# Kernel tuning notes

Measured on AMD Instinct MI355X. Metric: run time of the kernel, lower is better.

The kernel has to match this reference:

```python
"""Hybrid diffusion / flow-matching backbone: 4 layers of a parallel-head-group trunk.

Each layer: adaLN-modulated pre-RMSNorm -> ONE combined input projection whose columns are
partitioned between (A) a chunked gMLP spatial-gating mixer (4 channel groups, 128x128 position
mixing per group, bidirectional) and (B) grouped-query attention (8 q heads / 2 kv heads, QK-norm,
2-D axial rotary on the latent grid, 128-query blocks) -> concatenation over head groups -> ONE output
projection -> gated residual; then adaLN-modulated pre-RMSNorm -> squared-ReLU MLP -> gated residual.
Context tokens are an un-noised prefix through the same weights, modulated by c_ctx; context reads
only context, latent tokens attend in one softmax to all context keys plus all latent keys.

Inputs: x (BATCH, SEQ, D_MODEL), c (BATCH, D_MODEL), ctx (BATCH, CTX_LEN, D_MODEL), c_ctx (D_MODEL,),
per-layer stacked parameters. Output: latent stream (BATCH, SEQ, D_MODEL).
"""
import jax, jax.numpy as jnp
from jax import lax

D_MODEL = 1024
BATCH = 4
SEQ = 4096
DEPTH = 4

GRID_W = 64
CTX_LEN = 256
HEAD_DIM = 64
ATTN_DIM = D_MODEL // 2
N_Q_HEADS = ATTN_DIM // HEAD_DIM
N_KV_HEADS = N_Q_HEADS // 4
Q_PER_KV = N_Q_HEADS // N_KV_HEADS
KV_DIM = N_KV_HEADS * HEAD_DIM
GMLP_DIM = D_MODEL - ATTN_DIM
GMLP_GROUP_DIM = 128
N_GMLP_GROUPS = GMLP_DIM // GMLP_GROUP_DIM
CHUNK = 128
MIX_DIM = ATTN_DIM + GMLP_DIM
IN_DIM = ATTN_DIM + 2 * KV_DIM + 2 * GMLP_DIM
FF_DIM = 4 * D_MODEL
Q_BLOCK = 128
ROPE_THETA = 10000.0
EPS = 1e-6
N_MOD = 6


def rmsnorm(x, g):
    xf = x.astype(jnp.float32)
    y = xf * lax.rsqrt(jnp.mean(xf * xf, axis=-1, keepdims=True) + EPS)
    return (y * g.astype(jnp.float32)).astype(x.dtype)


def group_layernorm(v, g):
    vf = v.astype(jnp.float32)
    mu = jnp.mean(vf, axis=-1, keepdims=True)
    var = jnp.mean(jnp.square(vf - mu), axis=-1, keepdims=True)
    return ((vf - mu) * lax.rsqrt(var + EPS) * g.astype(jnp.float32)).astype(v.dtype)


def modulation(cond, w_mod, b_mod):
    m = jax.nn.silu(cond) @ w_mod + b_mod
    return m.reshape(m.shape[:-1] + (N_MOD, D_MODEL))


def modulate(h, shift, scale):
    return h * (1 + scale) + shift


def axial_rope_tables(n_lat):
    rows = n_lat // GRID_W
    row = jnp.repeat(jnp.arange(rows, dtype=jnp.float32), GRID_W)
    col = jnp.tile(jnp.arange(GRID_W, dtype=jnp.float32), rows)
    n_freq = HEAD_DIM // 4
    inv_freq = ROPE_THETA ** (-jnp.arange(n_freq, dtype=jnp.float32) / n_freq)
    ang = jnp.stack([row[:, None] * inv_freq, col[:, None] * inv_freq], axis=1)
    return jnp.cos(ang), jnp.sin(ang)


def apply_rope(x, cos, sin):
    xf = x.astype(jnp.float32).reshape(x.shape[:-1] + (2, 2, HEAD_DIM // 4))
    x1, x2 = xf[..., 0, :], xf[..., 1, :]
    out = jnp.stack([x1 * cos - x2 * sin, x2 * cos + x1 * sin], axis=-2)
    return out.reshape(x.shape).astype(x.dtype)


def q_heads(q):
    b, n, _ = q.shape
    return q.reshape(b, n, N_KV_HEADS, Q_PER_KV, HEAD_DIM).transpose(0, 2, 3, 1, 4)


def kv_heads(k):
    b, n, _ = k.shape
    return k.reshape(b, n, N_KV_HEADS, HEAD_DIM).transpose(0, 2, 1, 3)


def gqa_blocks(q, k, v):
    b, kvh, g, n, dh = q.shape
    nb = n // Q_BLOCK
    qb = jnp.moveaxis(q.reshape(b, kvh, g, nb, Q_BLOCK, dh), 3, 0)

    def one_block(qblk):
        s = jnp.einsum('bkgqd,bkmd->bkgqm', qblk, k).astype(jnp.float32)
        p = jax.nn.softmax(s, axis=-1).astype(v.dtype)
        return jnp.einsum('bkgqm,bkmd->bkgqd', p, v)

    o = lax.map(one_block, qb)
    o = jnp.moveaxis(o, 0, 3).reshape(b, kvh, g, n, dh)
    return o.transpose(0, 3, 1, 2, 4).reshape(b, n, ATTN_DIM)


def chunk_gmlp(u, vg, w_s, b_s, g_norm):
    b, n, _ = u.shape
    u = jax.nn.gelu(u)
    vg = group_layernorm(jax.nn.gelu(vg).reshape(b, n, N_GMLP_GROUPS, GMLP_GROUP_DIM),
                         g_norm.reshape(N_GMLP_GROUPS, GMLP_GROUP_DIM))
    vc = vg.reshape(b, n // CHUNK, CHUNK, N_GMLP_GROUPS, GMLP_GROUP_DIM)
    mixed = jnp.einsum('gpq,bnqgc->bnpgc', w_s, vc) + b_s.T[None, None, :, :, None]
    return u * mixed.reshape(b, n, GMLP_DIM)


def sqrelu_mlp(h, w1, w2):
    return jnp.square(jax.nn.relu(h @ w1)) @ w2


def setup_inputs(seed: int = 0) -> dict:
    key = jax.random.key(seed)
    ks = jax.random.split(key, 17)
    f32 = jnp.float32
    nrm = lambda k, shape, s: (jax.random.normal(k, shape, f32) * s)
    gain = lambda k, shape: 1.0 + 0.02 * jax.random.normal(k, shape, f32)
    return {
        "x": nrm(ks[0], (BATCH, SEQ, D_MODEL), 1.0),
        "c": nrm(ks[1], (BATCH, D_MODEL), 1.0),
        "ctx": nrm(ks[2], (BATCH, CTX_LEN, D_MODEL), 1.0),
        "c_ctx": nrm(ks[3], (D_MODEL,), 1.0),
        "w_mod": nrm(ks[4], (DEPTH, D_MODEL, N_MOD * D_MODEL), D_MODEL ** -0.5),
        "b_mod": nrm(ks[5], (DEPTH, N_MOD * D_MODEL), 0.02),
        "norm1_g": gain(ks[6], (DEPTH, D_MODEL)),
        "w_in": nrm(ks[7], (DEPTH, D_MODEL, IN_DIM), D_MODEL ** -0.5),
        "q_norm_g": gain(ks[8], (DEPTH, HEAD_DIM)),
        "k_norm_g": gain(ks[9], (DEPTH, HEAD_DIM)),
        "gmlp_norm_g": gain(ks[10], (DEPTH, GMLP_DIM)),
        "w_spatial": nrm(ks[11], (DEPTH, N_GMLP_GROUPS, CHUNK, CHUNK), CHUNK ** -0.5),
        "b_spatial": gain(ks[12], (DEPTH, N_GMLP_GROUPS, CHUNK)),
        "w_out": nrm(ks[13], (DEPTH, MIX_DIM, D_MODEL), MIX_DIM ** -0.5),
        "norm2_g": gain(ks[14], (DEPTH, D_MODEL)),
        "w_ff1": nrm(ks[15], (DEPTH, D_MODEL, FF_DIM), D_MODEL ** -0.5),
        "w_ff2": nrm(ks[16], (DEPTH, FF_DIM, D_MODEL), FF_DIM ** -0.5),
    }


def reference(x, c, ctx, c_ctx, w_mod, b_mod, norm1_g, w_in, q_norm_g, k_norm_g, gmlp_norm_g,
              w_spatial, b_spatial, w_out, norm2_g, w_ff1, w_ff2):
    n_lat = x.shape[1]
    cos, sin = axial_rope_tables(n_lat)
    q_scale = HEAD_DIM ** -0.5
    kv_lo, kv_hi = ATTN_DIM, ATTN_DIM + 2 * KV_DIM
    x_lat, x_ctx = x, ctx
    for l in range(DEPTH):
        last = l == DEPTH - 1
        m_lat = modulation(c, w_mod[l], b_mod[l])
        m_ctx = modulation(c_ctx, w_mod[l], b_mod[l])
        sh1, sc1, ga1, sh2, sc2, ga2 = [m_lat[:, i, None, :] for i in range(N_MOD)]
        csh1, csc1, cga1, csh2, csc2, cga2 = [m_ctx[None, i, None, :] for i in range(N_MOD)]

        h_lat = modulate(rmsnorm(x_lat, norm1_g[l]), sh1, sc1)
        h_ctx = modulate(rmsnorm(x_ctx, norm1_g[l]), csh1, csc1)
        z_lat = h_lat @ w_in[l]
        q_l = z_lat[..., :ATTN_DIM]
        k_l = z_lat[..., kv_lo:kv_lo + KV_DIM]
        v_l = z_lat[..., kv_lo + KV_DIM:kv_hi]
        u_l = z_lat[..., kv_hi:kv_hi + GMLP_DIM]
        g_l = z_lat[..., kv_hi + GMLP_DIM:]
        if last:
            z_ctx = h_ctx @ w_in[l][:, kv_lo:kv_hi]
            k_c, v_c = z_ctx[..., :KV_DIM], z_ctx[..., KV_DIM:]
        else:
            z_ctx = h_ctx @ w_in[l]
            q_c = z_ctx[..., :ATTN_DIM]
            k_c = z_ctx[..., kv_lo:kv_lo + KV_DIM]
            v_c = z_ctx[..., kv_lo + KV_DIM:kv_hi]
            u_c = z_ctx[..., kv_hi:kv_hi + GMLP_DIM]
            g_c = z_ctx[..., kv_hi + GMLP_DIM:]

        qh_l = apply_rope(rmsnorm(q_heads(q_l), q_norm_g[l]), cos, sin) * q_scale
        kh_l = apply_rope(rmsnorm(kv_heads(k_l), k_norm_g[l]), cos, sin)
        kh_c = rmsnorm(kv_heads(k_c), k_norm_g[l])
        vh_c = kv_heads(v_c)
        k_all = jnp.concatenate([kh_c, kh_l], axis=2)
        v_all = jnp.concatenate([vh_c, kv_heads(v_l)], axis=2)
        attn_lat = gqa_blocks(qh_l, k_all, v_all)
        gm_lat = chunk_gmlp(u_l, g_l, w_spatial[l], b_spatial[l], gmlp_norm_g[l])
        x_lat = x_lat + ga1 * (jnp.concatenate([attn_lat, gm_lat], axis=-1) @ w_out[l])
        x_lat = x_lat + ga2 * sqrelu_mlp(modulate(rmsnorm(x_lat, norm2_g[l]), sh2, sc2),
                                         w_ff1[l], w_ff2[l])

        if not last:
            qh_c = rmsnorm(q_heads(q_c), q_norm_g[l]) * q_scale
            attn_ctx = gqa_blocks(qh_c, kh_c, vh_c)
            gm_ctx = chunk_gmlp(u_c, g_c, w_spatial[l], b_spatial[l], gmlp_norm_g[l])
            x_ctx = x_ctx + cga1 * (jnp.concatenate([attn_ctx, gm_ctx], axis=-1) @ w_out[l])
            x_ctx = x_ctx + cga2 * sqrelu_mlp(modulate(rmsnorm(x_ctx, norm2_g[l]), csh2, csc2),
                                              w_ff1[l], w_ff2[l])
    return x_lat
```

## Files before the change

kernel.hip:

```cpp
#include <hip/hip_runtime.h>
#include <hip/hip_cooperative_groups.h>
#include <stdint.h>
#include <cstdio>
namespace cg = cooperative_groups;

#ifndef MK_COOP
#define MK_COOP 1
#endif

#define DI __device__ __forceinline__
#define LDSP __attribute__((address_space(3)))
typedef LDSP char* ldsp_t;
typedef unsigned short bf16_t;
typedef short bf16x8 __attribute__((ext_vector_type(8)));
typedef float f32x2 __attribute__((ext_vector_type(2)));
typedef float f32x4 __attribute__((ext_vector_type(4)));
typedef float f32x16 __attribute__((ext_vector_type(16)));
typedef unsigned u32x2 __attribute__((ext_vector_type(2)));
typedef unsigned u32x4 __attribute__((ext_vector_type(4)));
typedef __bf16 bf2_t __attribute__((ext_vector_type(2)));

constexpr int DM = 1024, NB = 4, SEQ = 4096, DEPTH = 4, CTXL = 256;
constexpr int NLAT = NB * SEQ;
constexpr int NCTX = NB * CTXL;
constexpr int NTOK = NLAT + NCTX;
constexpr int IN_DIM = 1792, FF = 4096, NKEY = CTXL + SEQ;
constexpr float EPS = 1e-6f;
constexpr float LOG2E = 1.4426950408889634f;

struct Params {
    const float *x, *c, *ctx, *c_ctx, *w_mod, *b_mod, *norm1_g, *w_in, *q_norm_g, *k_norm_g, *gmlp_norm_g, *w_spatial, *b_spatial, *w_out, *norm2_g, *w_ff1, *w_ff2;
    float* out;
    bf16_t *wt_in, *wt_out, *wt_ff1, *wt_ff2, *ws_bf;
    float *mod, *rope, *xc, *smax, *ss, *shw_in, *shw_ff1;
    bf16_t *H, *Q, *Qc, *K, *Vt, *U, *MIX, *ACT;
};

DI unsigned pk2(float a, float b) { f32x2 v = {a, b}; bf2_t r = __builtin_convertvector(v, bf2_t); return __builtin_bit_cast(unsigned, r); }
DI bf16_t f2bf(float a) { return (bf16_t)(pk2(a, 0.f) & 0xffffu); }
DI float fexp2(float x) { return __builtin_amdgcn_exp2f(x); }
DI float gelu_tanh(float x) {
    const float y = 0.7978845608028654f * (x + 0.044715f * x * x * x);
    return x / (1.f + fexp2(-2.f * LOG2E * y));
}
DI float* xrow_ptr(const Params& p, int row) { return row < NLAT ? p.out + (size_t)row * DM : p.xc + (size_t)(row - NLAT) * DM; }

DI void transpose_tile(const float* __restrict__ src, bf16_t* __restrict__ dst, int K, int N, int tk, int tn, ldsp_t smem) {
    LDSP float* t = (LDSP float*)smem;
    const int tid = threadIdx.x, k0 = tk * 64, n0 = tn * 256;
    f32x4 v[8];
#pragma unroll
    for (int i = 0; i < 8; ++i) v[i] = *(const f32x4*)(src + (size_t)(k0 + (tid >> 6) + 8 * i) * N + n0 + (tid & 63) * 4);
#pragma unroll
    for (int i = 0; i < 8; ++i) {
        const int k = (tid >> 6) + 8 * i, n4 = (tid & 63) * 4;
        t[k * 257 + n4 + 0] = v[i][0]; t[k * 257 + n4 + 1] = v[i][1]; t[k * 257 + n4 + 2] = v[i][2]; t[k * 257 + n4 + 3] = v[i][3];
    }
    __syncthreads();
#pragma unroll
    for (int j = 0; j < 4; ++j) {
        const int n = (tid >> 3) + 64 * j, k8 = (tid & 7) * 8;
        u32x4 w;
        w[0] = pk2(t[(k8 + 0) * 257 + n], t[(k8 + 1) * 257 + n]);
        w[1] = pk2(t[(k8 + 2) * 257 + n], t[(k8 + 3) * 257 + n]);
        w[2] = pk2(t[(k8 + 4) * 257 + n], t[(k8 + 5) * 257 + n]);
        w[3] = pk2(t[(k8 + 6) * 257 + n], t[(k8 + 7) * 257 + n]);
        *(u32x4*)(dst + (size_t)(n0 + n) * K + k0 + k8) = w;
    }
    __syncthreads();
}

DI void mod_unit(const Params& p, int l, int cgi, ldsp_t smem) {
    LDSP float* s = (LDSP float*)smem;
    LDSP float* red = (LDSP float*)(smem + 20480);
    const int tid = threadIdx.x;
    for (int i = tid; i < 5 * 1024; i += 512) {
        const int cnd = i >> 10, k = i & 1023;
        const float v = cnd < 4 ? p.c[cnd * 1024 + k] : p.c_ctx[k];
        s[i] = v / (1.f + fexp2(-LOG2E * v));
    }
    __syncthreads();
    const int c4 = tid & 15, ks = tid >> 4;
    f32x4 acc[5];
#pragma unroll
    for (int q = 0; q < 5; ++q) acc[q] = (f32x4){0.f, 0.f, 0.f, 0.f};
    const float* wp = p.w_mod + ((size_t)l * 1024 + ks * 32) * 6144 + cgi * 64 + c4 * 4;
#pragma unroll 8
    for (int kk = 0; kk < 32; ++kk) {
        const f32x4 w = *(const f32x4*)(wp + (size_t)kk * 6144);
        const int k = ks * 32 + kk;
#pragma unroll
        for (int q = 0; q < 5; ++q) acc[q] += w * s[q * 1024 + k];
    }
#pragma unroll
    for (int q = 0; q < 5; ++q)
#pragma unroll
        for (int j = 0; j < 4; ++j) red[(ks * 5 + q) * 64 + c4 * 4 + j] = acc[q][j];
    __syncthreads();
    if (tid < 320) {
        const int q = tid >> 6, col = tid & 63;
        float a = 0.f;
        for (int k2 = 0; k2 < 32; ++k2) a += red[(k2 * 5 + q) * 64 + col];
        const int j = cgi * 64 + col;
        p.mod[((size_t)l * 5 + q) * 6144 + j] = a + p.b_mod[(size_t)l * 6144 + j];
    }
    __syncthreads();
}

DI void phase0(const Params& p, ldsp_t smem) {
    constexpr int T_IN = 16 * 7, T_OUT = 16 * 4, T_FF1 = 16 * 16, T_FF2 = 64 * 4;
    constexpr int T_L = T_IN + T_OUT + T_FF1 + T_FF2;
    constexpr int U_T = DEPTH * T_L;
    constexpr int U_MOD = DEPTH * 96;
    constexpr int U_WS = 64;
    constexpr int U_ALL = U_MOD + U_T + U_WS + 1;
    for (int u = blockIdx.x; u < U_ALL; u += gridDim.x) {
        if (u < U_MOD) { mod_unit(p, u / 96, u % 96, smem); continue; }
        int v = u - U_MOD;
        if (v < U_T) {
            const int l = v / T_L; int r = v % T_L;
            if (r < T_IN) { transpose_tile(p.w_in + (size_t)l * DM * IN_DIM, p.wt_in + (size_t)l * IN_DIM * DM, DM, IN_DIM, r / 7, r % 7, smem); continue; }
            r -= T_IN;
            if (r < T_OUT) { transpose_tile(p.w_out + (size_t)l * DM * DM, p.wt_out + (size_t)l * DM * DM, DM, DM, r / 4, r % 4, smem); continue; }
            r -= T_OUT;
            if (r < T_FF1) { transpose_tile(p.w_ff1 + (size_t)l * DM * FF, p.wt_ff1 + (size_t)l * FF * DM, DM, FF, r / 16, r % 16, smem); continue; }
            r -= T_FF1;
            transpose_tile(p.w_ff2 + (size_t)l * FF * DM, p.wt_ff2 + (size_t)l * DM * FF, FF, DM, r / 4, r % 4, smem); continue;
        }
        v -= U_T;
        if (v < U_WS) {
            const size_t i = ((size_t)v * 512 + threadIdx.x) * 8;
            const f32x4 a = *(const f32x4*)(p.w_spatial + i), b = *(const f32x4*)(p.w_spatial + i + 4);
            u32x4 w; w[0] = pk2(a[0], a[1]); w[1] = pk2(a[2], a[3]); w[2] = pk2(b[0], b[1]); w[3] = pk2(b[2], b[3]);
            *(u32x4*)(p.ws_bf + i) = w;
            continue;
        }
        int ti = threadIdx.x;
        asm volatile("" : "+v"(ti));
        if (ti < DEPTH) {
            float mq = 0.f, mk = 0.f;
            for (int i = 0; i < 64; ++i) { mq = fmaxf(mq, fabsf(p.q_norm_g[ti * 64 + i])); mk = fmaxf(mk, fabsf(p.k_norm_g[ti * 64 + i])); }
            p.smax[ti] = 8.f * mq * mk;
        }
        for (int i = threadIdx.x; i < 1024; i += 512) {
            const int pos = i >> 4, f = i & 15;
            const float inv = fexp2(-(float)f * (13.287712379549449f / 16.f));
            const float rev = (float)pos * inv * 0.15915494309189535f;
            p.rope[i] = __builtin_amdgcn_cosf(rev);
            p.rope[1024 + i] = __builtin_amdgcn_sinf(rev);
        }
    }
}

DI void phase1(const Params& p) {
    int tid = threadIdx.x;
    asm volatile("" : "+v"(tid));
    const int lane = tid & 63, wid = tid >> 6;
    const int gw = blockIdx.x * 8 + wid, nw = gridDim.x * 8;
    for (int row = gw; row < NTOK; row += nw) {
        const float* src = row < NLAT ? p.x + (size_t)row * DM : p.ctx + (size_t)(row - NLAT) * DM;
        const int cond = row < NLAT ? (row >> 12) : 4;
        const float* mp = p.mod + ((size_t)cond) * 6144;
        f32x4 v[4];
        float ss = 0.f;
#pragma unroll
        for (int i = 0; i < 4; ++i) { v[i] = *(const f32x4*)(src + i * 256 + lane * 4); ss += v[i][0] * v[i][0] + v[i][1] * v[i][1] + v[i][2] * v[i][2] + v[i][3] * v[i][3]; }
#pragma unroll
        for (int o = 1; o < 64; o <<= 1) ss += __shfl_xor(ss, o);
        if (lane < 16) p.ss[(size_t)row * 16 + lane] = lane == 0 ? ss : 0.f;
        bf16_t* hp = p.H + (size_t)row * DM;
        float* xw = xrow_ptr(p, row);
#pragma unroll
        for (int i = 0; i < 4; ++i) {
            const int idx = i * 256 + lane * 4;
            const f32x4 gg = *(const f32x4*)(p.norm1_g + idx), sc = *(const f32x4*)(mp + DM + idx);
            f32x4 y;
#pragma unroll
// ... 24 lines not shown
                u32x4 aw;
#pragma unroll
                for (int j = 0; j < 4; ++j) {
                    float a0 = sv[2 * j], a1 = sv[2 * j + 1];
                    const unsigned hi = pk2(a0, a1);
                    if (fr >= 5) { a0 -= __uint_as_float(hi << 16); a1 -= __uint_as_float(hi & 0xffff0000u); }
                    aw[j] = fr < 5 ? hi : (fr < 10 ? pk2(a0, a1) : 0u);
                }
                acc = __builtin_amdgcn_mfma_f32_16x16x32_bf16(__builtin_bit_cast(bf16x8, aw), wv, acc, 0, 0, 0);
            }
            const float r4 = __shfl(acc[0], fr + 16);
            const float r5 = __shfl(acc[1], fr + 16), r6 = __shfl(acc[2], fr + 16), r7 = __shfl(acc[3], fr + 16);
            const float r8 = __shfl(acc[0], fr + 32), r9 = __shfl(acc[1], fr + 32);
            if (fq == 0) {
                dst[(size_t)0 * N + n0 + fr] = acc[0] + r5;
                dst[(size_t)1 * N + n0 + fr] = acc[1] + r6;
                dst[(size_t)2 * N + n0 + fr] = acc[2] + r7;
                dst[(size_t)3 * N + n0 + fr] = acc[3] + r8;
                dst[(size_t)4 * N + n0 + fr] = r4 + r9;
            }
        }
    }
}

constexpr int G_TILE_B = 256 * 64 * 2, G_STAGE_B = 2 * G_TILE_B;
DI int lds_byte2(int r, int c) {
    const int st = (r >> 4) * 2 + (c >> 5), ob = (r & 15) * 64 + (c & 31) * 2;
    return st * 1024 + (ob ^ (((ob >> 9) & 1) << 5));
}
DI void stage_rc2(int b, int& R, int& C) {
    const int st = b >> 10, sb = b & 1023, swz = sb ^ (((sb >> 9) & 1) << 5);
    R = (st >> 1) * 16 + swz / 64;
    C = (st & 1) * 32 + (swz % 64) / 2;
}
#define WAIT_V0() asm volatile("s_waitcnt vmcnt(0)" ::: "memory")

struct TileCtx { int brow, bcol, pn, wr, wc, fr, fq, wid, lane, l; };

DI void tile_coords(int L, int nM, int nN, int& pm, int& pn) {
    const int nwg = nM * nN;
    int wgid = L;
    { const int q = nwg / 8, r = nwg % 8, xcd = wgid % 8, off = wgid / 8; wgid = (xcd < r ? xcd * (q + 1) : r * (q + 1) + (xcd - r) * q) + off; }
    const int nig = 8 * nN, gid = wgid / nig, fm = gid * 8, gsz = (nM - fm) < 8 ? (nM - fm) : 8;
    pm = fm + ((wgid % nig) % gsz); pn = (wgid % nig) / gsz;
}

DI void wave_put(ldsp_t wb, int rowl, int n, int fq, u32x2 w) {
    const int chunk = n * 2 + (fq >> 1);
    *(LDSP u32x2*)(wb + rowl * 128 + ((chunk ^ (rowl & 7)) << 4) + (fq & 1) * 8) = w;
}
DI void wave_rows_store(ldsp_t wb, int lane, bf16_t* dst0, size_t ld) {
#pragma unroll
    for (int i = 0; i < 8; ++i) {
        const int row = i * 8 + (lane >> 3), ch = lane & 7;
        const u32x4 v = *(const LDSP u32x4*)(wb + row * 128 + ((ch ^ (row & 7)) << 4));
        *(u32x4*)(dst0 + (size_t)row * ld + ch * 8) = v;
    }
}

template <int EK> struct EpiResid {
    static DI void run(const f32x4 (&acc)[8][4], const TileCtx& tc, const Params& p, ldsp_t wb) {
        constexpr int GI = EK == 1 ? 2 : 5;
        const int cond = tc.brow < NLAT ? (tc.brow >> 12) : 4;
        const float* gate = p.mod + ((size_t)tc.l * 5 + cond) * 6144 + GI * DM;
        const int col0 = tc.bcol + tc.wc * 64 + tc.fq * 4;
        const bool has_next = EK == 1 || tc.l + 1 < DEPTH;
// ... 84 lines not shown
                    ss += __shfl_xor(ss, 16);
                    ss += __shfl_xor(ss, 32);
                    const float rstd = rsqrtf(ss * (1.f / 64.f) + EPS) * osc;
                    const int t = row & 4095;
#pragma unroll
                    for (int ax = 0; ax < 2; ++ax) {
                        f32x4 x1 = acc[m][2 * ax] * rstd * gv[2 * ax], x2 = acc[m][2 * ax + 1] * rstd * gv[2 * ax + 1];
                        if (lat) {
                            const int pos = ax == 0 ? (t >> 6) : (t & 63);
                            const f32x4 cs = *(const f32x4*)(p.rope + pos * 16 + fq * 4), sn = *(const f32x4*)(p.rope + 1024 + pos * 16 + fq * 4);
                            const f32x4 o1 = x1 * cs - x2 * sn, o2 = x2 * cs + x1 * sn;
                            x1 = o1; x2 = o2;
                        }
                        u32x2 w; w[0] = pk2(x1[0], x1[1]); w[1] = pk2(x1[2], x1[3]);
                        wave_put(wb, mm * 16 + fr, 2 * ax, fq, w);
                        w[0] = pk2(x2[0], x2[1]); w[1] = pk2(x2[2], x2[3]);
                        wave_put(wb, mm * 16 + fr, 2 * ax + 1, fq, w);
                    }
                }
                const int row0 = tc.brow + tc.wr * 128 + h * 64;
                bf16_t* dst0;
                if (lat) {
                    const int b = row0 >> 12, t0 = row0 & 4095;
                    dst0 = isq ? p.Q + ((size_t)(b * 8 + head) * SEQ + t0) * 64 : p.K + ((size_t)(b * 2 + head) * NKEY + CTXL + t0) * 64;
                } else {
                    const int r2 = row0 - NLAT, b = r2 >> 8, t0 = r2 & 255;
                    dst0 = isq ? p.Qc + ((size_t)(b * 8 + head) * CTXL + t0) * 64 : p.K + ((size_t)(b * 2 + head) * NKEY + t0) * 64;
                }
                wave_rows_store(wb, tc.lane, dst0, 64);
            }
        } else if (BRK == 1) {
            const int kvh = wc - 2;
#pragma unroll
            for (int m = 0; m < 8; ++m) { __builtin_amdgcn_sched_barrier(0);
                const int row = tc.brow + tc.wr * 128 + m * 16 + fr;
                int b, pos;
                if (row < NLAT) { b = row >> 12; pos = CTXL + (row & 4095); } else { const int r2 = row - NLAT; b = r2 >> 8; pos = r2 & 255; }
                const int k16 = pos & 15;
                pos = (pos & ~15) | ((((k16 >> 2) & 1) << 3) + (k16 & 3) + ((k16 >> 3) << 2));
                bf16_t* dst = p.Vt + (size_t)(b * 2 + kvh) * 64 * NKEY + pos;
#pragma unroll
                for (int n = 0; n < 4; ++n)
#pragma unroll
                    for (int j = 0; j < 4; ++j) dst[(size_t)(n * 16 + fq * 4 + j) * NKEY] = f2bf(acc[m][n][j]);
            }
        } else if (BRK == 2) {
#pragma unroll
            for (int h = 0; h < 2; ++h) {
#pragma unroll
                for (int mm = 0; mm < 4; ++mm) {
                    const int m = h * 4 + mm;
#pragma unroll
                    for (int n = 0; n < 4; ++n) {
                        u32x2 w; w[0] = pk2(gelu_tanh(acc[m][n][0]), gelu_tanh(acc[m][n][1])); w[1] = pk2(gelu_tanh(acc[m][n][2]), gelu_tanh(acc[m][n][3]));
                        wave_put(wb, mm * 16 + fr, n, fq, w);
                    }
                }
                wave_rows_store(wb, tc.lane, p.U + (size_t)(tc.brow + tc.wr * 128 + h * 64) * 1024 + (pn - 3) * 256 + wc * 64, 1024);
            }
        }
    }
};

template <int EK>
DI void gemm_stream(const Params& p, int l, const bf16_t* __restrict__ A, const bf16_t* __restrict__ Bt, int M, int N, int K, ldsp_t shm) {
    const int nM = M / 256, nN = N / 256, nwg = nM * nN;
    int L = blockIdx.x;
    if (L >= nwg) return;
#define G_SA(b) (shm + (b) * G_STAGE_B)
#define G_SB(b) (shm + (b) * G_STAGE_B + G_TILE_B)
#define G_LANE_SETUP() \
    int tid_ = threadIdx.x; \
    asm volatile("" : "+v"(tid_));    \
    const int wid = tid_ >> 6, lane = tid_ & 63, wr = wid >> 2, wc = wid & 3, fr = lane & 15, fq = lane >> 4; \
    unsigned soff[4];        \
    _Pragma("unroll") for (int i = 0; i < 4; ++i) { int sR, sC; stage_rc2(wid * 1024 + i * 8192 + lane * 16, sR, sC); soff[i] = (unsigned)(sR * K + sC) * 2u; }
#define G_STAGE(Ap, Bp, buf, kt) do { const char* ab_ = (const char*)(Ap) + (size_t)(kt) * 128; const char* bb_ = (const char*)(Bp) + (size_t)(kt) * 128; \
      _Pragma("unroll") for (int i = 0; i < 4; ++i) { \
        __builtin_amdgcn_global_load_lds((const unsigned*)(ab_ + soff[i]), (LDSP unsigned*)(G_SA(buf) + wid * 1024 + i * 8192), 16, 0, 0); \
        __builtin_amdgcn_global_load_lds((const unsigned*)(bb_ + soff[i]), (LDSP unsigned*)(G_SB(buf) + wid * 1024 + i * 8192), 16, 0, 0); } } while (0)
    const int nt = K / 64;
    int pm, pn;
    tile_coords(L, nM, nN, pm, pn);
    const bf16_t* Ab = A + (size_t)pm * 256 * K;
    const bf16_t* Bb = Bt + (size_t)pn * 256 * K;
    { G_LANE_SETUP(); (void)wr; (void)wc; (void)fr; (void)fq; G_STAGE(Ab, Bb, 0, 0); WAIT_V0(); __syncthreads(); }
    while (true) {
        G_LANE_SETUP();
        const int aoff = lds_byte2(wr * 128 + fr, fq * 8), boff = lds_byte2(wc * 64 + fr, fq * 8);
        f32x4 acc[8][4];
#pragma unroll
        for (int m = 0; m < 8; ++m)
#pragma unroll
            for (int n = 0; n < 4; ++n) acc[m][n] = (f32x4){0.f, 0.f, 0.f, 0.f};
        const int Ln = L + gridDim.x;
        const bool has_next = Ln < nwg;
        int pm2 = pm, pn2 = pn;
        if (has_next) tile_coords(Ln, nM, nN, pm2, pn2);
        const bf16_t* Ab2 = A + (size_t)pm2 * 256 * K;
        const bf16_t* Bb2 = Bt + (size_t)pn2 * 256 * K;
        for (int t = 0; t < nt; ++t) {
            const int cur = t & 1;
            if (t + 1 < nt) G_STAGE(Ab, Bb, cur ^ 1, t + 1);
            else if (has_next) G_STAGE(Ab2, Bb2, cur ^ 1, 0);
#pragma unroll
            for (int ks = 0; ks < 2; ++ks) {
                bf16x8 At[8], Bf[4];
#pragma unroll
                for (int m = 0; m < 8; ++m) At[m] = *(const LDSP bf16x8*)(G_SA(cur) + aoff + m * 2048 + ks * 1024);
#pragma unroll
                for (int n = 0; n < 4; ++n) Bf[n] = *(const LDSP bf16x8*)(G_SB(cur) + boff + n * 2048 + ks * 1024);
                __builtin_amdgcn_sched_barrier(0);
#pragma unroll
                for (int m = 0; m < 8; ++m)
#pragma unroll
                    for (int n = 0; n < 4; ++n) acc[m][n] = __builtin_amdgcn_mfma_f32_16x16x32_bf16(Bf[n], At[m], acc[m][n], 0, 0, 0);
                __builtin_amdgcn_sched_barrier(0);
            }
            WAIT_V0(); __syncthreads();
        }
        {
            int tid2 = threadIdx.x, pme = pm, pne = pn;
            asm volatile("" : "+v"(tid2), "+s"(pme), "+s"(pne));
            TileCtx tc;
            tc.wid = tid2 >> 6; tc.lane = tid2 & 63; tc.wr = tc.wid >> 2; tc.wc = tc.wid & 3; tc.fr = tc.lane & 15; tc.fq = tc.lane >> 4; tc.l = l;
            tc.brow = pme * 256; tc.bcol = pne * 256; tc.pn = pne;
            ldsp_t ex = shm + G_STAGE_B + tc.wid * 8192;
            if (EK == 0 || EK == 2) {
                const int cond = tc.brow < NLAT ? (tc.brow >> 12) : 4;
                const float* ssp = p.ss + ((size_t)(l * 2 + (EK == 0 ? 0 : 1)) * NTOK + tc.brow + tc.wr * 128 + tc.fr) * 16 + tc.fq * 4;
                const float* shw = (EK == 0 ? p.shw_in + ((size_t)l * 5 + cond) * IN_DIM : p.shw_ff1 + ((size_t)l * 5 + cond) * FF) + tc.bcol + tc.wc * 64 + tc.fq * 4;
                f32x4 shv[4];
#pragma unroll
                for (int n = 0; n < 4; ++n) shv[n] = *(const f32x4*)(shw + n * 16);
#pragma unroll
                for (int m = 0; m < 8; ++m) {
                    const f32x4 pp = *(const f32x4*)(ssp + m * 256);
                    float sq = pp[0] + pp[1] + pp[2] + pp[3];
                    sq += __shfl_xor(sq, 16);
                    sq += __shfl_xor(sq, 32);
                    const float rstd = rsqrtf(sq * (1.f / DM) + EPS);
#pragma unroll
                    for (int n = 0; n < 4; ++n) acc[m][n] = acc[m][n] * rstd + shv[n];
                }
            }
            if (EK == 0) {
                if (pne < 2) EpiIn<0>::run(acc, tc, p, ex);
                else if (pne == 2) EpiIn<1>::run(acc, tc, p, ex);
                else EpiIn<2>::run(acc, tc, p, ex);
            } else if (EK == 1) EpiResid<1>::run(acc, tc, p, ex);
            else if (EK == 2) EpiFF1::run(acc, tc, p, ex);
            else EpiResid<3>::run(acc, tc, p, ex);
        }
// ... 7 lines not shown
DI void ctx_item(const Params& p, int l, int grow, int gcol, int slot, f32x4 s0, f32x4 s1, bool lead) {
    if (EK == 2) {
        const float* pp = p.ss + ((size_t)(l * 2 + 1) * NTOK + NLAT + grow) * 16;
        const f32x4 q0 = *(const f32x4*)pp, q1 = *(const f32x4*)(pp + 4), q2 = *(const f32x4*)(pp + 8), q3 = *(const f32x4*)(pp + 12);
        const f32x4 qs = q0 + q1 + q2 + q3;
        const float rstd = rsqrtf((qs[0] + qs[1] + qs[2] + qs[3]) * (1.f / DM) + EPS);
        const float* shw = p.shw_ff1 + ((size_t)l * 5 + 4) * FF + gcol;
        const f32x4 h0 = *(const f32x4*)shw, h1 = *(const f32x4*)(shw + 4);
        s0 = s0 * rstd + h0; s1 = s1 * rstd + h1;
#pragma unroll
        for (int j = 0; j < 4; ++j) { float r0 = fmaxf(s0[j], 0.f), r1 = fmaxf(s1[j], 0.f); s0[j] = r0 * r0; s1[j] = r1 * r1; }
        u32x4 w; w[0] = pk2(s0[0], s0[1]); w[1] = pk2(s0[2], s0[3]); w[2] = pk2(s1[0], s1[1]); w[3] = pk2(s1[2], s1[3]);
        *(u32x4*)(p.ACT + (size_t)(NLAT + grow) * FF + gcol) = w;
    } else {
        const float* gate = p.mod + ((size_t)l * 5 + 4) * 6144 + (EK == 1 ? 2 : 5) * DM + gcol;
        float* xr = p.xc + (size_t)grow * DM + gcol;
        const f32x4 g0 = *(const f32x4*)gate, g1 = *(const f32x4*)(gate + 4);
        f32x4 x0 = *(const f32x4*)xr, x1 = *(const f32x4*)(xr + 4);
        x0 += g0 * s0; x1 += g1 * s1;
        *(f32x4*)xr = x0; *(f32x4*)(xr + 4) = x1;
        const int ln = EK == 1 ? l : l + 1;
        const float* gnx = (EK == 1 ? p.norm2_g : p.norm1_g) + (size_t)ln * DM + gcol;
        const float* scn = p.mod + ((size_t)ln * 5 + 4) * 6144 + (EK == 1 ? 4 : 1) * DM + gcol;
        const f32x4 a0 = *(const f32x4*)gnx * (1.f + *(const f32x4*)scn), a1 = *(const f32x4*)(gnx + 4) * (1.f + *(const f32x4*)(scn + 4));
        const f32x4 y0 = x0 * a0, y1 = x1 * a1;
        u32x4 w; w[0] = pk2(y0[0], y0[1]); w[1] = pk2(y0[2], y0[3]); w[2] = pk2(y1[0], y1[1]); w[3] = pk2(y1[2], y1[3]);
        *(u32x4*)(p.H + (size_t)(NLAT + grow) * DM + gcol) = w;
        float part = x0[0] * x0[0] + x0[1] * x0[1] + x0[2] * x0[2] + x0[3] * x0[3] + x1[0] * x1[0] + x1[1] * x1[1] + x1[2] * x1[2] + x1[3] * x1[3];
        part += __shfl_xor(part, 1); part += __shfl_xor(part, 2); part += __shfl_xor(part, 4);
        if (lead) p.ss[((size_t)(ln * 2 + (EK == 1 ? 1 : 0)) * NTOK + NLAT + grow) * 16 + slot] = part;
    }
}

template <int EK, int TS>
DI void ctx_tiles(const Params& p, int l, const bf16_t* __restrict__ A, const bf16_t* __restrict__ Bt, int N, int K, ldsp_t shm) {
    constexpr int WM = TS / 2, WN = TS / 4, MT = WM / 16, NT = WN / 16;
    constexpr int TILE_A = TS * 64 * 2, PP = TILE_A / 8192;
    const int ntn = N / TS, ntiles = (NCTX / TS) * ntn, nt = K / 64;
    for (int u = blockIdx.x; u < ntiles; u += gridDim.x) {
        const int tm = u / ntn, tn = u % ntn;
        int tid = threadIdx.x;
        asm volatile("" : "+v"(tid));
        const int wid = tid >> 6, lane = tid & 63, wr = wid >> 2, wc = wid & 3, fr = lane & 15, fq = lane >> 4;
        unsigned soff[PP];
#pragma unroll
        for (int i = 0; i < PP; ++i) { int sR, sC; stage_rc2((wid * PP + i) * 1024 + lane * 16, sR, sC); soff[i] = (unsigned)(sR * K + sC) * 2u; }
        const bf16_t* Ab = A + (size_t)tm * TS * K;
        const bf16_t* Bb = Bt + (size_t)tn * TS * K;
#define C_STAGE(buf, kt) do { const char* ab_ = (const char*)Ab + (size_t)(kt) * 128; const char* bb_ = (const char*)Bb + (size_t)(kt) * 128; \
      _Pragma("unroll") for (int i = 0; i < PP; ++i) { \
        __builtin_amdgcn_global_load_lds((const unsigned*)(ab_ + soff[i]), (LDSP unsigned*)(shm + (buf) * 2 * TILE_A + (wid * PP + i) * 1024), 16, 0, 0); \
        __builtin_amdgcn_global_load_lds((const unsigned*)(bb_ + soff[i]), (LDSP unsigned*)(shm + (buf) * 2 * TILE_A + TILE_A + (wid * PP + i) * 1024), 16, 0, 0); } } while (0)
        f32x4 acc[MT][NT];
#pragma unroll
        for (int m = 0; m < MT; ++m)
#pragma unroll
            for (int n = 0; n < NT; ++n) acc[m][n] = (f32x4){0.f, 0.f, 0.f, 0.f};
        C_STAGE(0, 0); WAIT_V0(); __syncthreads();
        for (int t = 0; t < nt; ++t) {
            const int cur = t & 1;
            if (t + 1 < nt) C_STAGE(cur ^ 1, t + 1);
            ldsp_t sa = shm + cur * 2 * TILE_A, sb = sa + TILE_A;
#pragma unroll
            for (int ks = 0; ks < 2; ++ks) {
                bf16x8 At[MT], Bf[NT];
#pragma unroll
                for (int m = 0; m < MT; ++m) At[m] = *(const LDSP bf16x8*)(sa + lds_byte2(wr * WM + m * 16 + fr, ks * 32 + fq * 8));
#pragma unroll
                for (int n = 0; n < NT; ++n) Bf[n] = *(const LDSP bf16x8*)(sb + lds_byte2(wc * WN + n * 16 + fr, ks * 32 + fq * 8));
#pragma unroll
                for (int m = 0; m < MT; ++m)
#pragma unroll
                    for (int n = 0; n < NT; ++n) acc[m][n] = __builtin_amdgcn_mfma_f32_16x16x32_bf16(Bf[n], At[m], acc[m][n], 0, 0, 0);
            }
            WAIT_V0(); __syncthreads();
        }
#pragma unroll
        for (int m = 0; m < MT; ++m)
#pragma unroll
            for (int n = 0; n < NT; ++n) {
                const int row = wr * WM + m * 16 + fr, ch = (wc * WN + n * 16 + fq * 4) >> 2;
                *(LDSP f32x4*)(shm + row * (TS * 4) + ((ch ^ (row & 15)) << 4)) = acc[m][n];
            }
        __syncthreads();
#pragma unroll
        for (int it = 0; it < (TS * TS / 8) / 512; ++it) {
            const int item = it * 512 + tid, row = item / (TS / 8), c8 = item % (TS / 8);
            const f32x4 s0 = *(const LDSP f32x4*)(shm + row * (TS * 4) + (((2 * c8) ^ (row & 15)) << 4));
            const f32x4 s1 = *(const LDSP f32x4*)(shm + row * (TS * 4) + (((2 * c8 + 1) ^ (row & 15)) << 4));
            ctx_item<EK>(p, l, tm * TS + row, tn * TS + c8 * 8, tn, s0, s1, c8 == 0);
        }
        __syncthreads();
    }
}

DI void attn_unit(const Params& p, int l, int b, int kvh, int qb, bool isctx, ldsp_t smem) {
    int tid = threadIdx.x;
    asm volatile("" : "+v"(tid));
    const int wid = tid >> 6, lane = tid & 63, r = lane & 31, hh = lane >> 5;
    const int head = kvh * 4 + (wid >> 1);
    const int t0 = qb * 64 + (wid & 1) * 32;
    const int nkeys = isctx ? CTXL : NKEY;
// ... 141 lines not shown
    const float bs = p.b_spatial[(size_t)(l * 4 + g) * 128 + prow];
    const int row = T * 128 + prow;
    const bf16_t* up = p.U + (size_t)row * 1024 + g * 128 + fq * 4;
    bf16_t* mp = p.MIX + (size_t)row * DM + 512 + g * 128 + fq * 4;
#pragma unroll
    for (int n = 0; n < 8; ++n) {
        const u32x2 uu = *(const u32x2*)(up + n * 16);
        const float u0 = __uint_as_float(uu[0] << 16), u1 = __uint_as_float(uu[0] & 0xffff0000u), u2 = __uint_as_float(uu[1] << 16), u3 = __uint_as_float(uu[1] & 0xffff0000u);
        u32x2 w; w[0] = pk2((acc[n][0] + bs) * u0, (acc[n][1] + bs) * u1); w[1] = pk2((acc[n][2] + bs) * u2, (acc[n][3] + bs) * u3);
        *(u32x2*)(mp + n * 16) = w;
    }
    __syncthreads();
}

DI void mixer_phase(const Params& p, int l, ldsp_t smem) {
    const bool last = l == DEPTH - 1;
    for (int u = blockIdx.x; u < 512; u += gridDim.x) attn_unit(p, l, (u & 7) >> 1, u & 1, u >> 3, false, smem);
    if (!last)
        for (int u = blockIdx.x; u < 32; u += gridDim.x) attn_unit(p, l, (u & 7) >> 1, u & 1, u >> 3, true, smem);
    const int nT = last ? 128 : 136;
    for (int u = blockIdx.x; u < nT * 4; u += gridDim.x) gmlp_unit(p, l, u >> 2, u & 3, smem);
}

constexpr int N_PHASES = 2 + DEPTH * 5;
DI void run_phase(const Params& p, int ph, ldsp_t smem) {
    if (ph == 0) { phase0(p, smem); return; }
    if (ph == 1) { phase1(p); return; }
    const int l = (ph - 2) / 5, k = (ph - 2) % 5;
    const bool last = l == DEPTH - 1;
    switch (k) {
        case 0: gemm_stream<0>(p, l, p.H, p.wt_in + (size_t)l * IN_DIM * DM, NTOK, IN_DIM, DM, smem); break;
        case 1: mixer_phase(p, l, smem); break;
        case 2: gemm_stream<1>(p, l, p.MIX, p.wt_out + (size_t)l * DM * DM, NLAT, DM, DM, smem);
                if (!last) ctx_tiles<1, 64>(p, l, p.MIX + (size_t)NLAT * DM, p.wt_out + (size_t)l * DM * DM, DM, DM, smem);
                break;
        case 3: gemm_stream<2>(p, l, p.H, p.wt_ff1 + (size_t)l * FF * DM, NLAT, FF, DM, smem);
                if (!last) ctx_tiles<2, 128>(p, l, p.H + (size_t)NLAT * DM, p.wt_ff1 + (size_t)l * FF * DM, FF, DM, smem);
                break;
        default: gemm_stream<3>(p, l, p.ACT, p.wt_ff2 + (size_t)l * DM * FF, NLAT, DM, FF, smem);
                if (!last) ctx_tiles<3, 64>(p, l, p.ACT + (size_t)NLAT * FF, p.wt_ff2 + (size_t)l * DM * FF, DM, FF, smem);
                break;
    }
}

template <bool COOP>
__global__ void __launch_bounds__(512) mk_kernel(Params p, int ph_lo, int ph_hi) {
    __shared__ __attribute__((aligned(1024))) char smem_raw[2 * G_STAGE_B + 8192];
    ldsp_t smem = (ldsp_t)smem_raw;
    for (int ph = ph_lo; ph < ph_hi; ++ph) {
        run_phase(p, ph, smem);
#ifdef DUP_K
        if (ph > 1 && (ph - 2) % 5 == DUP_K) { cg::this_grid().sync(); run_phase(p, ph, smem); }
#endif
        if (COOP && ph + 1 < ph_hi) cg::this_grid().sync();
    }
}

extern "C" void kernel_launch(void* const* d_in, const int* in_sizes, int n_in, void* d_out, int out_size, void* d_ws, size_t ws_size, hipStream_t stream) {
    Params p{};
    p.x = (const float*)d_in[0]; p.c = (const float*)d_in[1]; p.ctx = (const float*)d_in[2]; p.c_ctx = (const float*)d_in[3];
    p.w_mod = (const float*)d_in[4]; p.b_mod = (const float*)d_in[5]; p.norm1_g = (const float*)d_in[6]; p.w_in = (const float*)d_in[7];
    p.q_norm_g = (const float*)d_in[8]; p.k_norm_g = (const float*)d_in[9]; p.gmlp_norm_g = (const float*)d_in[10]; p.w_spatial = (const float*)d_in[11];
    p.b_spatial = (const float*)d_in[12]; p.w_out = (const float*)d_in[13]; p.norm2_g = (const float*)d_in[14]; p.w_ff1 = (const float*)d_in[15]; p.w_ff2 = (const float*)d_in[16];
    p.out = (float*)d_out;
    char* w = (char*)d_ws; size_t off = 0;
    auto take = [&](size_t bytes) { char* r = w + off; off += (bytes + 1023) & ~(size_t)1023; return r; };
    p.wt_in = (bf16_t*)take((size_t)DEPTH * IN_DIM * DM * 2);
    p.wt_out = (bf16_t*)take((size_t)DEPTH * DM * DM * 2);
    p.wt_ff1 = (bf16_t*)take((size_t)DEPTH * FF * DM * 2);
    p.wt_ff2 = (bf16_t*)take((size_t)DEPTH * FF * DM * 2);
    p.ws_bf = (bf16_t*)take((size_t)DEPTH * 4 * 128 * 128 * 2);
    p.mod = (float*)take((size_t)DEPTH * 5 * 6144 * 4);
    p.rope = (float*)take(2048 * 4);
// ... 37 lines not shown
```

Measured before the change: 3.566 ms.

## Software-pipeline GEMM LDS reads with MFMA, deepen ctx K-tiles, stage V transpose via LDS

The main streaming GEMM loop is restructured so LDS fragment reads for the next half-tile are issued while MFMAs for the previous half run, with setprio around the MFMA bursts and the last MFMA group drained after the loop. The context-token GEMM tiles gain a templated K-depth (256 or 128 instead of 64), giving fewer barriers per tile. The V-transpose epilogue now writes through a swizzled LDS buffer and stores whole rows instead of scattered 2-byte global writes. It also includes minor tweaks: rcp instead of divide in gelu and forcing tid into VGPRs. The extra live fragment registers may add register pressure and reduce occupancy.

```diff
diff --git a/kernel.hip b/kernel.hip
--- a/kernel.hip
+++ b/kernel.hip
@@ -41,13 +41,15 @@
 DI float fexp2(float x) { return __builtin_amdgcn_exp2f(x); }
 DI float gelu_tanh(float x) {
     const float y = 0.7978845608028654f * (x + 0.044715f * x * x * x);
-    return x / (1.f + fexp2(-2.f * LOG2E * y));
+    return x * __builtin_amdgcn_rcpf(1.f + fexp2(-2.f * LOG2E * y));
 }
 DI float* xrow_ptr(const Params& p, int row) { return row < NLAT ? p.out + (size_t)row * DM : p.xc + (size_t)(row - NLAT) * DM; }
 
 DI void transpose_tile(const float* __restrict__ src, bf16_t* __restrict__ dst, int K, int N, int tk, int tn, ldsp_t smem) {
     LDSP float* t = (LDSP float*)smem;
-    const int tid = threadIdx.x, k0 = tk * 64, n0 = tn * 256;
+    int tid = threadIdx.x;
+    asm volatile("" : "+v"(tid));
+    const int k0 = tk * 64, n0 = tn * 256;
     f32x4 v[8];
 #pragma unroll
     for (int i = 0; i < 8; ++i) v[i] = *(const f32x4*)(src + (size_t)(k0 + (tid >> 6) + 8 * i) * N + n0 + (tid & 63) * 4);
@@ -73,7 +75,8 @@
 DI void mod_unit(const Params& p, int l, int cgi, ldsp_t smem) {
     LDSP float* s = (LDSP float*)smem;
     LDSP float* red = (LDSP float*)(smem + 20480);
-    const int tid = threadIdx.x;
+    int tid = threadIdx.x;
+    asm volatile("" : "+v"(tid));
     for (int i = tid; i < 5 * 1024; i += 512) {
         const int cnd = i >> 10, k = i & 1023;
         const float v = cnd < 4 ? p.c[cnd * 1024 + k] : p.c_ctx[k];
@@ -129,7 +132,9 @@
         }
         v -= U_T;
         if (v < U_WS) {
-            const size_t i = ((size_t)v * 512 + threadIdx.x) * 8;
+            int tw = threadIdx.x;
+            asm volatile("" : "+v"(tw));
+            const size_t i = ((size_t)v * 512 + tw) * 8;
             const f32x4 a = *(const f32x4*)(p.w_spatial + i), b = *(const f32x4*)(p.w_spatial + i + 4);
             u32x4 w; w[0] = pk2(a[0], a[1]); w[1] = pk2(a[2], a[3]); w[2] = pk2(b[0], b[1]); w[3] = pk2(b[2], b[3]);
             *(u32x4*)(p.ws_bf + i) = w;
@@ -142,7 +147,7 @@
             for (int i = 0; i < 64; ++i) { mq = fmaxf(mq, fabsf(p.q_norm_g[ti * 64 + i])); mk = fmaxf(mk, fabsf(p.k_norm_g[ti * 64 + i])); }
             p.smax[ti] = 8.f * mq * mk;
         }
-        for (int i = threadIdx.x; i < 1024; i += 512) {
+        for (int i = ti; i < 1024; i += 512) {
             const int pos = i >> 4, f = i & 15;
             const float inv = fexp2(-(float)f * (13.287712379549449f / 16.f));
             const float rev = (float)pos * inv * 0.15915494309189535f;
@@ -233,6 +238,15 @@
     const int st = b >> 10, sb = b & 1023, swz = sb ^ (((sb >> 9) & 1) << 5);
     R = (st >> 1) * 16 + swz / 64;
     C = (st & 1) * 32 + (swz % 64) / 2;
+}
+template <int KS> DI int lds_byte_ks(int r, int c) {
+    const int st = (r >> 4) * KS + (c >> 5), ob = (r & 15) * 64 + (c & 31) * 2;
+    return st * 1024 + (ob ^ (((ob >> 9) & 1) << 5));
+}
+template <int KS> DI void stage_rc_ks(int b, int& R, int& C) {
+    const int st = b >> 10, sb = b & 1023, swz = sb ^ (((sb >> 9) & 1) << 5);
+    R = (st / KS) * 16 + swz / 64;
+    C = (st % KS) * 32 + (swz % 64) / 2;
 }
 #define WAIT_V0() asm volatile("s_waitcnt vmcnt(0)" ::: "memory")
 
@@ -383,17 +397,24 @@
         } else if (BRK == 1) {
             const int kvh = wc - 2;
 #pragma unroll
-            for (int m = 0; m < 8; ++m) { __builtin_amdgcn_sched_barrier(0);
-                const int row = tc.brow + tc.wr * 128 + m * 16 + fr;
-                int b, pos;
-                if (row < NLAT) { b = row >> 12; pos = CTXL + (row & 4095); } else { const int r2 = row - NLAT; b = r2 >> 8; pos = r2 & 255; }
-                const int k16 = pos & 15;
-                pos = (pos & ~15) | ((((k16 >> 2) & 1) << 3) + (k16 & 3) + ((k16 >> 3) << 2));
-                bf16_t* dst = p.Vt + (size_t)(b * 2 + kvh) * 64 * NKEY + pos;
-#pragma unroll
-                for (int n = 0; n < 4; ++n)
-#pragma unroll
-                    for (int j = 0; j < 4; ++j) dst[(size_t)(n * 16 + fq * 4 + j) * NKEY] = f2bf(acc[m][n][j]);
+            for (int h = 0; h < 2; ++h) {
+#pragma unroll
+                for (int mm = 0; mm < 4; ++mm) {
+                    const int m = h * 4 + mm;
+                    const int key = mm * 16 + fr, k16 = key & 15;
+                    const int kp = (key & ~15) | ((((k16 >> 2) & 1) << 3) + (k16 & 3) + ((k16 >> 3) << 2));
+#pragma unroll
+                    for (int n = 0; n < 4; ++n)
+#pragma unroll
+                        for (int j = 0; j < 4; ++j) {
+                            const int d = n * 16 + fq * 4 + j;
+                            *(LDSP bf16_t*)(wb + d * 128 + (((kp >> 3) ^ (d & 7)) << 4) + (kp & 7) * 2) = f2bf(acc[m][n][j]);
+                        }
+                }
+                const int row0 = tc.brow + tc.wr * 128 + h * 64;
+                int b, pos0;
+                if (row0 < NLAT) { b = row0 >> 12; pos0 = CTXL + (row0 & 4095); } else { const int r2 = row0 - NLAT; b = r2 >> 8; pos0 = r2 & 255; }
+                wave_rows_store(wb, tc.lane, p.Vt + (size_t)(b * 2 + kvh) * 64 * NKEY + pos0, NKEY);
             }
         } else if (BRK == 2) {
 #pragma unroll
@@ -450,26 +471,32 @@
         if (has_next) tile_coords(Ln, nM, nN, pm2, pn2);
         const bf16_t* Ab2 = A + (size_t)pm2 * 256 * K;
         const bf16_t* Bb2 = Bt + (size_t)pn2 * 256 * K;
+        bf16x8 Aa[4], Ab_[4], Bk0[4], Bk1[4];
+#define G_RDA(AF, buf, ks, mh) do { _Pragma("unroll") for (int m = 0; m < 4; ++m) AF[m] = *(const LDSP bf16x8*)(G_SA(buf) + aoff + ((mh) * 4 + m) * 2048 + (ks) * 1024); } while (0)
+#define G_RDB(BF, buf, ks) do { _Pragma("unroll") for (int n = 0; n < 4; ++n) BF[n] = *(const LDSP bf16x8*)(G_SB(buf) + boff + n * 2048 + (ks) * 1024); } while (0)
+#define G_MMA(AF, BF, mh) do { __builtin_amdgcn_s_setprio(1); \
+            _Pragma("unroll") for (int m = 0; m < 4; ++m) _Pragma("unroll") for (int n = 0; n < 4; ++n) \
+                acc[(mh) * 4 + m][n] = __builtin_amdgcn_mfma_f32_16x16x32_bf16(BF[n], AF[m], acc[(mh) * 4 + m][n], 0, 0, 0); \
+            __builtin_amdgcn_s_setprio(0); } while (0)
+#define G_SB0() __builtin_amdgcn_sched_barrier(0)
         for (int t = 0; t < nt; ++t) {
             const int cur = t & 1;
+            G_RDA(Aa, cur, 0, 0); G_RDB(Bk0, cur, 0); G_SB0();
+            if (t > 0) G_MMA(Ab_, Bk1, 1);
+            G_SB0();
             if (t + 1 < nt) G_STAGE(Ab, Bb, cur ^ 1, t + 1);
             else if (has_next) G_STAGE(Ab2, Bb2, cur ^ 1, 0);
-#pragma unroll
-            for (int ks = 0; ks < 2; ++ks) {
-                bf16x8 At[8], Bf[4];
-#pragma unroll
-                for (int m = 0; m < 8; ++m) At[m] = *(const LDSP bf16x8*)(G_SA(cur) + aoff + m * 2048 + ks * 1024);
-#pragma unroll
-                for (int n = 0; n < 4; ++n) Bf[n] = *(const LDSP bf16x8*)(G_SB(cur) + boff + n * 2048 + ks * 1024);
-                __builtin_amdgcn_sched_barrier(0);
-#pragma unroll
-                for (int m = 0; m < 8; ++m)
-#pragma unroll
-                    for (int n = 0; n < 4; ++n) acc[m][n] = __builtin_amdgcn_mfma_f32_16x16x32_bf16(Bf[n], At[m], acc[m][n], 0, 0, 0);
-                __builtin_amdgcn_sched_barrier(0);
-            }
+            G_RDA(Ab_, cur, 0, 1); G_SB0();
+            G_MMA(Aa, Bk0, 0); G_SB0();
+            G_RDA(Aa, cur, 1, 0); G_RDB(Bk1, cur, 1); G_SB0();
+            G_MMA(Ab_, Bk0, 1); G_SB0();
+            G_RDA(Ab_, cur, 1, 1); G_SB0();
+            G_MMA(Aa, Bk1, 0); G_SB0();
+            asm volatile("s_waitcnt lgkmcnt(0)" ::: "memory");
             WAIT_V0(); __syncthreads();
         }
+        G_MMA(Ab_, Bk1, 1);
+        G_SB0();
         {
             int tid2 = threadIdx.x, pme = pm, pne = pn;
             asm volatile("" : "+v"(tid2), "+s"(pme), "+s"(pne));
@@ -543,11 +570,11 @@
     }
 }
 
-template <int EK, int TS>
+template <int EK, int TS, int KS>
 DI void ctx_tiles(const Params& p, int l, const bf16_t* __restrict__ A, const bf16_t* __restrict__ Bt, int N, int K, ldsp_t shm) {
-    constexpr int WM = TS / 2, WN = TS / 4, MT = WM / 16, NT = WN / 16;
-    constexpr int TILE_A = TS * 64 * 2, PP = TILE_A / 8192;
-    const int ntn = N / TS, ntiles = (NCTX / TS) * ntn, nt = K / 64;
+    constexpr int WM = TS / 2, WN = TS / 4, MT = WM / 16, NT = WN / 16, BKC = 32 * KS;
+    constexpr int TILE_A = TS * BKC * 2, PP = TILE_A / 8192;
+    const int ntn = N / TS, ntiles = (NCTX / TS) * ntn, nt = K / BKC;
     for (int u = blockIdx.x; u < ntiles; u += gridDim.x) {
         const int tm = u / ntn, tn = u % ntn;
         int tid = threadIdx.x;
@@ -555,10 +582,10 @@
         const int wid = tid >> 6, lane = tid & 63, wr = wid >> 2, wc = wid & 3, fr = lane & 15, fq = lane >> 4;
         unsigned soff[PP];
 #pragma unroll
-        for (int i = 0; i < PP; ++i) { int sR, sC; stage_rc2((wid * PP + i) * 1024 + lane * 16, sR, sC); soff[i] = (unsigned)(sR * K + sC) * 2u; }
+        for (int i = 0; i < PP; ++i) { int sR, sC; stage_rc_ks<KS>((wid * PP + i) * 1024 + lane * 16, sR, sC); soff[i] = (unsigned)(sR * K + sC) * 2u; }
         const bf16_t* Ab = A + (size_t)tm * TS * K;
         const bf16_t* Bb = Bt + (size_t)tn * TS * K;
-#define C_STAGE(buf, kt) do { const char* ab_ = (const char*)Ab + (size_t)(kt) * 128; const char* bb_ = (const char*)Bb + (size_t)(kt) * 128; \
+#define C_STAGE(buf, kt) do { const char* ab_ = (const char*)Ab + (size_t)(kt) * (BKC * 2); const char* bb_ = (const char*)Bb + (size_t)(kt) * (BKC * 2); \
       _Pragma("unroll") for (int i = 0; i < PP; ++i) { \
         __builtin_amdgcn_global_load_lds((const unsigned*)(ab_ + soff[i]), (LDSP unsigned*)(shm + (buf) * 2 * TILE_A + (wid * PP + i) * 1024), 16, 0, 0); \
         __builtin_amdgcn_global_load_lds((const unsigned*)(bb_ + soff[i]), (LDSP unsigned*)(shm + (buf) * 2 * TILE_A + TILE_A + (wid * PP + i) * 1024), 16, 0, 0); } } while (0)
@@ -567,18 +594,19 @@
         for (int m = 0; m < MT; ++m)
 #pragma unroll
             for (int n = 0; n < NT; ++n) acc[m][n] = (f32x4){0.f, 0.f, 0.f, 0.f};
+        const int aoff = lds_byte_ks<KS>(wr * WM + fr, fq * 8), boff = lds_byte_ks<KS>(wc * WN + fr, fq * 8);
         C_STAGE(0, 0); WAIT_V0(); __syncthreads();
         for (int t = 0; t < nt; ++t) {
             const int cur = t & 1;
             if (t + 1 < nt) C_STAGE(cur ^ 1, t + 1);
             ldsp_t sa = shm + cur * 2 * TILE_A, sb = sa + TILE_A;
 #pragma unroll
-            for (int ks = 0; ks < 2; ++ks) {
+            for (int ks = 0; ks < KS; ++ks) {
                 bf16x8 At[MT], Bf[NT];
 #pragma unroll
-                for (int m = 0; m < MT; ++m) At[m] = *(const LDSP bf16x8*)(sa + lds_byte2(wr * WM + m * 16 + fr, ks * 32 + fq * 8));
-#pragma unroll
-                for (int n = 0; n < NT; ++n) Bf[n] = *(const LDSP bf16x8*)(sb + lds_byte2(wc * WN + n * 16 + fr, ks * 32 + fq * 8));
+                for (int m = 0; m < MT; ++m) At[m] = *(const LDSP bf16x8*)(sa + aoff + m * (KS * 1024) + ks * 1024);
+#pragma unroll
+                for (int n = 0; n < NT; ++n) Bf[n] = *(const LDSP bf16x8*)(sb + boff + n * (KS * 1024) + ks * 1024);
 #pragma unroll
                 for (int m = 0; m < MT; ++m)
 #pragma unroll
@@ -786,13 +814,13 @@
         case 0: gemm_stream<0>(p, l, p.H, p.wt_in + (size_t)l * IN_DIM * DM, NTOK, IN_DIM, DM, smem); break;
         case 1: mixer_phase(p, l, smem); break;
         case 2: gemm_stream<1>(p, l, p.MIX, p.wt_out + (size_t)l * DM * DM, NLAT, DM, DM, smem);
-                if (!last) ctx_tiles<1, 64>(p, l, p.MIX + (size_t)NLAT * DM, p.wt_out + (size_t)l * DM * DM, DM, DM, smem);
+                if (!last) ctx_tiles<1, 64, 8>(p, l, p.MIX + (size_t)NLAT * DM, p.wt_out + (size_t)l * DM * DM, DM, DM, smem);
                 break;
         case 3: gemm_stream<2>(p, l, p.H, p.wt_ff1 + (size_t)l * FF * DM, NLAT, FF, DM, smem);
-                if (!last) ctx_tiles<2, 128>(p, l, p.H + (size_t)NLAT * DM, p.wt_ff1 + (size_t)l * FF * DM, FF, DM, smem);
+                if (!last) ctx_tiles<2, 128, 4>(p, l, p.H + (size_t)NLAT * DM, p.wt_ff1 + (size_t)l * FF * DM, FF, DM, smem);
                 break;
         default: gemm_stream<3>(p, l, p.ACT, p.wt_ff2 + (size_t)l * DM * FF, NLAT, DM, FF, smem);
-                if (!last) ctx_tiles<3, 64>(p, l, p.ACT + (size_t)NLAT * FF, p.wt_ff2 + (size_t)l * DM * FF, DM, FF, smem);
+                if (!last) ctx_tiles<3, 64, 8>(p, l, p.ACT + (size_t)NLAT * FF, p.wt_ff2 + (size_t)l * DM * FF, DM, FF, smem);
                 break;
     }
 }
```

Measured after the change: 3.523 ms. About the same (-1.2%).
